# Kernel optimization log

Hardware: AMD Instinct MI355X
Metric: run time of the kernel (lower is better)

## Reference

```python
"""Hybrid streaming-encoder residual block (Hymba-style parallel head groups).

Input  x: (BATCH, SEQ, D_MODEL) float32.
Output y: (BATCH, SEQ, D_MODEL).

Per layer (Conformer macaron layout, pre-RMSNorm everywhere):
  h = h + 1/2 * SwiGLU_1(RMSNorm(h))
  h = h + W_out[ norm(FoX heads) || norm(gated short-conv channels) ]   (one combined input projection)
  h = h + 1/2 * SwiGLU_2(RMSNorm(h))
  h = RMSNorm(h)
N_META learned meta tokens are prepended before the first layer and dropped at the end.
All mixers are strictly causal per frame (forgetting attention: s <= t; depthwise conv: left-padded),
which implies chunk-causality for chunks of CHUNK frames; meta tokens lead every sequence.
"""
import jax, jax.numpy as jnp
from jax import lax
import numpy as np

D_MODEL = 1024
BATCH = 4
SEQ = 8192
DEPTH = 1

N_META = 16
D_MIX = D_MODEL
D_ATTN = D_MIX // 2
D_CONV = D_MIX - D_ATTN
ATTN_HEADS = 8
HEAD_DIM = D_ATTN // ATTN_HEADS
CONV_WIDTH = 3
D_FF = 2816
Q_BLOCK = 128
EPS = 1e-6
MIX_IN_SIZES = (D_ATTN, D_ATTN, D_ATTN, ATTN_HEADS, D_CONV, D_CONV, D_CONV)
MIX_IN_WIDTH = sum(MIX_IN_SIZES)
MIX_IN_SPLITS = tuple(int(s) for s in np.cumsum(MIX_IN_SIZES)[:-1])


def rmsnorm(x, g):
    xf = x.astype(jnp.float32)
    y = xf * lax.rsqrt(jnp.mean(xf * xf, axis=-1, keepdims=True) + EPS)
    return (y * g.astype(jnp.float32)).astype(x.dtype)


def swiglu(h, w_in, w_out):
    gate, up = jnp.split(h @ w_in, 2, axis=-1)
    return (jax.nn.silu(gate) * up) @ w_out


def forgetting_attention(q, k, v, f_logit, b_forget, q_norm, k_norm):
    """FoX: softmax(q.k/sqrt(d) + F[t] - F[s]) over s <= t, F = cumsum log sigmoid(forget logits).
    q, k, v: (b, l, D_ATTN); f_logit: (b, l, H). Returns (b, l, D_ATTN)."""
    b, l, _ = q.shape
    q = rmsnorm(q.reshape(b, l, ATTN_HEADS, HEAD_DIM), q_norm)
    k = rmsnorm(k.reshape(b, l, ATTN_HEADS, HEAD_DIM), k_norm)
    v = v.reshape(b, l, ATTN_HEADS, HEAD_DIM)
    log_f = jax.nn.log_sigmoid((f_logit + b_forget).astype(jnp.float32))
    cum = jnp.cumsum(log_f, axis=1)
    lp = -(-l // Q_BLOCK) * Q_BLOCK
    pad = lp - l
    nb = lp // Q_BLOCK
    pad4 = ((0, 0), (0, pad), (0, 0), (0, 0))
    qh = jnp.pad(q, pad4).transpose(0, 2, 1, 3).astype(jnp.float32)
    kh = jnp.pad(k, pad4).transpose(0, 2, 1, 3).astype(jnp.float32)
    vh = jnp.pad(v, pad4).transpose(0, 2, 1, 3)
    cum_h = jnp.pad(cum, ((0, 0), (0, pad), (0, 0))).transpose(0, 2, 1)
    q_blocks = qh.reshape(b, ATTN_HEADS, nb, Q_BLOCK, HEAD_DIM).transpose(2, 0, 1, 3, 4)
    cq_blocks = cum_h.reshape(b, ATTN_HEADS, nb, Q_BLOCK).transpose(2, 0, 1, 3)
    kpos = jnp.arange(lp)
    scale = HEAD_DIM ** -0.5

    def one_block(args):
        qb, cqb, blk = args
        s = jnp.einsum('bhqd,bhkd->bhqk', qb, kh) * scale \
            + cqb[..., :, None] - cum_h[..., None, :]
        qpos = blk * Q_BLOCK + jnp.arange(Q_BLOCK)
        s = jnp.where(kpos[None, :] <= qpos[:, None], s, -jnp.inf)
        p = jax.nn.softmax(s, axis=-1)
        return jnp.einsum('bhqk,bhkd->bhqd', p.astype(vh.dtype), vh)

    o = lax.map(one_block, (q_blocks, cq_blocks, jnp.arange(nb)))
    o = o.transpose(1, 0, 3, 2, 4).reshape(b, lp, D_ATTN)[:, :l]
    return o.astype(q.dtype)


def gated_short_conv(gate_b, gate_c, u, conv_w):
    """y = B * causal_depthwise_conv3(C * u); inputs (b, l, D_CONV), conv_w (CONV_WIDTH, D_CONV)."""
    z = gate_c * u
    l = z.shape[1]
    zp = jnp.pad(z, ((0, 0), (CONV_WIDTH - 1, 0), (0, 0)))
    y = sum(zp[:, i:i + l] * conv_w[i] for i in range(CONV_WIDTH))
    return gate_b * y


def token_mixing(h, w_mix_in, b_forget, q_norm, k_norm, conv_w, attn_out_norm, conv_out_norm, w_mix_out):
    proj = h @ w_mix_in
    q, k, v, f_logit, gate_b, gate_c, u = jnp.split(proj, MIX_IN_SPLITS, axis=-1)
    o_attn = forgetting_attention(q, k, v, f_logit, b_forget, q_norm, k_norm)
    o_conv = gated_short_conv(gate_b, gate_c, u, conv_w)
    merged = jnp.concatenate([rmsnorm(o_attn, attn_out_norm), rmsnorm(o_conv, conv_out_norm)], axis=-1)
    return merged @ w_mix_out


def setup_inputs(seed: int = 0) -> dict:
    key = jax.random.key(seed)
    ks = jax.random.split(key, 20)
    f32 = jnp.float32
    nrm = lambda k, shape, s: jax.random.normal(k, shape, f32) * s
    gain = lambda k, shape: 1.0 + 0.02 * jax.random.normal(k, shape, f32)
    L = DEPTH
    return {
        "x": jax.random.normal(ks[0], (BATCH, SEQ, D_MODEL), f32),
        "meta_tokens": nrm(ks[1], (N_META, D_MODEL), 1.0),
        "ffn1_norm": gain(ks[2], (L, D_MODEL)),
        "ffn1_w_in": nrm(ks[3], (L, D_MODEL, 2 * D_FF), D_MODEL ** -0.5),
        "ffn1_w_out": nrm(ks[4], (L, D_FF, D_MODEL), D_FF ** -0.5),
        "mix_norm": gain(ks[5], (L, D_MODEL)),
        "w_mix_in": nrm(ks[6], (L, D_MODEL, MIX_IN_WIDTH), D_MODEL ** -0.5),
        "b_forget": nrm(ks[7], (L, ATTN_HEADS), 0.1),
        "q_norm": gain(ks[8], (L, HEAD_DIM)),
        "k_norm": gain(ks[9], (L, HEAD_DIM)),
        "conv_w": nrm(ks[10], (L, CONV_WIDTH, D_CONV), CONV_WIDTH ** -0.5),
        "attn_out_norm": gain(ks[11], (L, D_ATTN)),
        "conv_out_norm": gain(ks[12], (L, D_CONV)),
        "w_mix_out": nrm(ks[13], (L, D_MIX, D_MODEL), D_MIX ** -0.5),
        "ffn2_norm": gain(ks[14], (L, D_MODEL)),
        "ffn2_w_in": nrm(ks[15], (L, D_MODEL, 2 * D_FF), D_MODEL ** -0.5),
        "ffn2_w_out": nrm(ks[16], (L, D_FF, D_MODEL), D_FF ** -0.5),
        "final_norm": gain(ks[17], (L, D_MODEL)),
    }


def reference(x, meta_tokens, ffn1_norm, ffn1_w_in, ffn1_w_out, mix_norm, w_mix_in, b_forget,
              q_norm, k_norm, conv_w, attn_out_norm, conv_out_norm, w_mix_out,
              ffn2_norm, ffn2_w_in, ffn2_w_out, final_norm):
    b = x.shape[0]
    meta = jnp.broadcast_to(meta_tokens[None].astype(x.dtype), (b, N_META, D_MODEL))
    h = jnp.concatenate([meta, x], axis=1)
    for i in range(DEPTH):
        h = h + 0.5 * swiglu(rmsnorm(h, ffn1_norm[i]), ffn1_w_in[i], ffn1_w_out[i])
        h = h + token_mixing(rmsnorm(h, mix_norm[i]), w_mix_in[i], b_forget[i], q_norm[i], k_norm[i],
                             conv_w[i], attn_out_norm[i], conv_out_norm[i], w_mix_out[i])
        h = h + 0.5 * swiglu(rmsnorm(h, ffn2_norm[i]), ffn2_w_in[i], ffn2_w_out[i])
        h = rmsnorm(h, final_norm[i])
    return h[:, N_META:]
```

## Files before the change

### kernel.hip

```cpp
#include <hip/hip_runtime.h>
#include <hip/hip_cooperative_groups.h>
#include <cstdio>
#include <cstdint>
#include <cmath>
namespace cg = cooperative_groups;
namespace pg8 {
#define PG8_LAS __attribute__((address_space(3)))
typedef unsigned short bf16_t;
typedef short bf16x8 __attribute__((ext_vector_type(8)));
typedef float f32x4 __attribute__((ext_vector_type(4)));
typedef unsigned u32x4 __attribute__((ext_vector_type(4)));
constexpr int BM = 256, BK = 64, HALF = 128, HTB = HALF * BK * 2  , STAGE_BYTES = 8 * HTB, NXCD = 8, WGM = 8;

__host__ __device__ __forceinline__ int lds_byte(int r, int c) { const int st = (r >> 4) * 2 + (c >> 5), rr = r & 15, cc = c & 31, ob = rr * 64 + cc * 2; return st * 1024 + (ob ^ (((ob >> 9) & 1) << 5)); }
__host__ __device__ __forceinline__ void stage_rc(int b, int& R, int& C) { const int st = b / 1024, sb = b % 1024, swz = sb ^ (((sb >> 9) & 1) << 5); R = (st >> 1) * 16 + swz / 64; C = (st & 1) * 32 + (swz % 64) / 2; }
__host__ __device__ __forceinline__ int perm32(int rho) { const int n = rho >> 4, i = rho & 15; return 8 * (i >> 2) + 4 * n + (i & 3); }

struct Unit { int pm, pn; };
struct Gemm { const bf16_t* A; const bf16_t* Bt; int M, N, K; };

struct StaticOrder {
    int nM, nN, nwg, G, c;
    __host__ __device__ void init(int M, int N, int G_, int c_) { nM = M / BM; nN = N / BM; nwg = nM * nN; G = G_; c = c_; }
    __host__ __device__ bool next(int i, Unit& u) const {
// ... 186 lines not shown
#pragma unroll
                    for (int i = 0; i < 4; ++i) { const float g = acc[ai][0][m][n][i] * rs, up = acc[ai][1][m][n][i] * rs;
                        const float sg = __builtin_amdgcn_rcpf(1.0f + __builtin_amdgcn_exp2f(-g * LOG2E)); a[n * 4 + i] = g * sg * up; }
                u32x4 w; w.x = cvtpk(a[0], a[1]); w.y = cvtpk(a[2], a[3]); w.z = cvtpk(a[4], a[5]); w.w = cvtpk(a[6], a[7]);
                *(u32x4*)(O + (size_t)row * DFF + col0) = w;
            }
    }
};

template <bool F32OUT> struct EpiResid {
    static constexpr bool PERM = true, AFTER_DRAIN = false;
    const bf16_t* res; float* out; bf16_t* hb; float* part; float alpha;
    __device__ __forceinline__ void operator()(const f32x4 (&acc)[2][2][4][2], const pg8::Unit& u, int wr, int wc, int fr, int fq) const {
        const int row0 = u.pm * 256 + wr * 64 + fr, col0 = u.pn * 256 + wc * 32 + 8 * fq;
#pragma unroll
        for (int ai = 0; ai < 2; ++ai)
#pragma unroll
            for (int m = 0; m < 4; ++m) {
                const int row = row0 + ai * 128 + m * 16;
                float ss = 0.f;
#pragma unroll
                for (int bj = 0; bj < 2; ++bj) { const int c = col0 + 128 * bj;
                    const u32x4 rb = *(const u32x4*)(res + (size_t)row * D + c);
                    const f32x4 r0 = (f32x4){bf_lo(rb.x), bf_hi(rb.x), bf_lo(rb.y), bf_hi(rb.y)}, r1 = (f32x4){bf_lo(rb.z), bf_hi(rb.z), bf_lo(rb.w), bf_hi(rb.w)};
                    const f32x4 v0 = r0 + acc[ai][bj][m][0] * alpha, v1 = r1 + acc[ai][bj][m][1] * alpha;
                    if (F32OUT) { float* op = out + (size_t)row * D + c; *(f32x4*)op = v0; *(f32x4*)(op + 4) = v1; }
                    else { u32x4 w; w.x = cvtpk(v0[0], v0[1]); w.y = cvtpk(v0[2], v0[3]); w.z = cvtpk(v1[0], v1[1]); w.w = cvtpk(v1[2], v1[3]);
                        *(u32x4*)(hb + (size_t)row * D + c) = w; }
                    ss += (v0[0] * v0[0] + v0[1] * v0[1]) + (v0[2] * v0[2] + v0[3] * v0[3]) + (v1[0] * v1[0] + v1[1] * v1[1]) + (v1[2] * v1[2] + v1[3] * v1[3]); }
                ss += __shfl_xor(ss, 16); ss += __shfl_xor(ss, 32);
                if (fq == 0) part[(size_t)row * 16 + u.pn * 4 + wc] = ss;
            }
    }
};

struct EpiMixIn {
    static constexpr bool PERM = true, AFTER_DRAIN = false;
    bf16_t *Q, *K, *V, *B, *Z; float* logfT; const float* part; const float *qn, *kn, *bfg;
    __device__ __forceinline__ void operator()(const f32x4 (&acc)[2][2][4][2], const pg8::Unit& u, int wr, int wc, int fr, int fq) const {
        const int row0 = u.pm * 256 + wr * 64 + fr, pn = u.pn;
        if (pn < 4) {
            const float* gp = (pn < 2 ? qn : kn) + 8 * fq; bf16_t* base = pn < 2 ? Q : K; const float sc = pn < 2 ? 0.125f * LOG2E : 1.0f;
            const int head = (pn & 1) * 4 + wc;
            float g[2][8];
#pragma unroll
            for (int bj = 0; bj < 2; ++bj)
#pragma unroll
                for (int i = 0; i < 8; ++i) g[bj][i] = gp[bj * 32 + i] * sc;
#pragma unroll
            for (int ai = 0; ai < 2; ++ai)
#pragma unroll
                for (int m = 0; m < 4; ++m) {
                    const int row = row0 + ai * 128 + m * 16; const float rs = row_rstd(part, row);
                    float a[2][8]; float ss = 0.f;
#pragma unroll
                    for (int bj = 0; bj < 2; ++bj)
#pragma unroll
                        for (int i = 0; i < 8; ++i) { a[bj][i] = acc[ai][bj][m][i >> 2][i & 3] * rs; ss += a[bj][i] * a[bj][i]; }
                    ss += __shfl_xor(ss, 16); ss += __shfl_xor(ss, 32);
                    const float rr = 1.0f / sqrtf(ss * (1.0f / 64.0f) + EPS);
#pragma unroll
                    for (int bj = 0; bj < 2; ++bj) { u32x4 w;
                        w.x = cvtpk(a[bj][0] * rr * g[bj][0], a[bj][1] * rr * g[bj][1]); w.y = cvtpk(a[bj][2] * rr * g[bj][2], a[bj][3] * rr * g[bj][3]);
                        w.z = cvtpk(a[bj][4] * rr * g[bj][4], a[bj][5] * rr * g[bj][5]); w.w = cvtpk(a[bj][6] * rr * g[bj][6], a[bj][7] * rr * g[bj][7]);
                        *(u32x4*)(base + (size_t)row * DH + head * 64 + bj * 32 + 8 * fq) = w; }
                }
        } else if (pn < 8) {
            bf16_t* base = pn < 6 ? V : B; const int col0 = (pn & 1) * 256 + wc * 32 + 8 * fq;
#pragma unroll
            for (int ai = 0; ai < 2; ++ai)
#pragma unroll
                for (int m = 0; m < 4; ++m) {
                    const int row = row0 + ai * 128 + m * 16; const float rs = row_rstd(part, row);
#pragma unroll
                    for (int bj = 0; bj < 2; ++bj) { const f32x4 v0 = acc[ai][bj][m][0] * rs, v1 = acc[ai][bj][m][1] * rs; u32x4 w;
                        w.x = cvtpk(v0[0], v0[1]); w.y = cvtpk(v0[2], v0[3]); w.z = cvtpk(v1[0], v1[1]); w.w = cvtpk(v1[2], v1[3]);
                        *(u32x4*)(base + (size_t)row * DH + col0 + 128 * bj) = w; }
                }
        } else if (pn < 12) {
            const int col0 = (pn - 8) * 128 + wc * 32 + 8 * fq;
#pragma unroll
            for (int ai = 0; ai < 2; ++ai)
#pragma unroll
                for (int m = 0; m < 4; ++m) {
                    const int row = row0 + ai * 128 + m * 16; const float rs = row_rstd(part, row); const float r2 = rs * rs;
                    const f32x4 v0 = acc[ai][0][m][0] * acc[ai][1][m][0] * r2, v1 = acc[ai][0][m][1] * acc[ai][1][m][1] * r2; u32x4 w;
                    w.x = cvtpk(v0[0], v0[1]); w.y = cvtpk(v0[2], v0[3]); w.z = cvtpk(v1[0], v1[1]); w.w = cvtpk(v1[2], v1[3]);
                    *(u32x4*)(Z + (size_t)row * DH + col0) = w;
                }
        }
    }
};

__device__ __forceinline__ void conv_item(const float* W, int N, int K, bf16_t* WT, int dr0, int sc0, int nvalid, const float* ks, int kb, LAS float* scr, int lane) {
    const int k0 = 64 * kb, n = lane & 31;
#pragma unroll 8
    for (int i = 0; i < 32; ++i) { const int kk = 2 * i + (lane >> 5);
        float v = 0.f; if (n < nvalid) { v = W[(size_t)(k0 + kk) * N + sc0 + n]; if (ks) v *= ks[k0 + kk]; }
        scr[kk * 33 + n] = v; }
    asm volatile("s_waitcnt lgkmcnt(0)" ::: "memory");
    const int c = lane & 7;
#pragma unroll
    for (int j = 0; j < 4; ++j) { const int nn = (lane >> 3) + 8 * j; const LAS float* s = scr + (8 * c) * 33 + nn;
        u32x4 o; o.x = cvtpk(s[0 * 33], s[1 * 33]); o.y = cvtpk(s[2 * 33], s[3 * 33]); o.z = cvtpk(s[4 * 33], s[5 * 33]); o.w = cvtpk(s[6 * 33], s[7 * 33]);
        *(u32x4*)(WT + (size_t)(dr0 + nn) * K + k0 + 8 * c) = o; }
    asm volatile("s_waitcnt lgkmcnt(0)" ::: "memory");
}

struct Args { const float* in[18]; float* out; unsigned char* ws; };
enum { I_X = 0, I_META, I_F1N, I_F1WI, I_F1WO, I_MIXN, I_WMI, I_BF, I_QN, I_KN, I_CW, I_AON, I_CON, I_WMO, I_F2N, I_F2WI, I_F2WO, I_FN };

__device__ __forceinline__ void p0_prologue(const Args& a, LAS unsigned char* lds, int gw, int NGW, int wave, int lane) {
    unsigned char* ws = a.ws;
    LAS float* scr = (LAS float*)(lds + wave * 16384);
    constexpr int I_IN = (2 * DFF / 32) * (D / 64), I_OUT = (D / 32) * (DFF / 64), I_MI = (NMI / 32) * (D / 64), I_MO = (D / 32) * (D / 64);
    constexpr int NITEMS = 2 * I_IN + 2 * I_OUT + I_MI + I_MO;
    for (int it = gw; it < NITEMS; it += NGW) {
        int r = it;
        if (r < 2 * I_IN) { const int which = r >= I_IN; r -= which * I_IN; const int nblk = 2 * DFF / 32, kb = r / nblk, dr0 = (r % nblk) * 32;
            const int pn = dr0 >> 8, within = dr0 & 255, bj = within >> 7, i0 = within & 127;
            conv_item(a.in[which ? I_F2WI : I_F1WI], 2 * DFF, D, (bf16_t*)(ws + (which ? WS_W2 : WS_W1)), dr0, bj * DFF + pn * 128 + i0, 32, a.in[which ? I_F2N : I_F1N], kb, scr, lane); continue; }
        r -= 2 * I_IN;
        if (r < 2 * I_OUT) { const int which = r >= I_OUT; r -= which * I_OUT; const int nblk = D / 32, kb = r / nblk, dr0 = (r % nblk) * 32;
            conv_item(a.in[which ? I_F2WO : I_F1WO], D, DFF, (bf16_t*)(ws + (which ? WS_W2O : WS_W1O)), dr0, dr0, 32, nullptr, kb, scr, lane); continue; }
        r -= 2 * I_OUT;
        if (r < I_MI) { const int nblk = NMI / 32, kb = r / nblk, dr0 = (r % nblk) * 32;
            const int pn = dr0 >> 8, within = dr0 & 255, bj = within >> 7, i0 = within & 127, wcw = i0 >> 5;
            int sc0, nv = 32;
            if (pn < 4) sc0 = (pn >> 1) * 512 + ((pn & 1) * 4 + wcw) * 64 + bj * 32;
            else if (pn < 6) sc0 = dr0;
            else if (pn < 8) sc0 = 1544 + (dr0 - 1536);
            else if (pn < 12) sc0 = (bj ? 2568 : 2056) + 128 * (pn - 8) + i0;
            else { sc0 = 1536; nv = (dr0 == 3072) ? 8 : 0; }
            conv_item(a.in[I_WMI], 3080, D, (bf16_t*)(ws + WS_WMI), dr0, sc0, nv, a.in[I_MIXN], kb, scr, lane); continue; }
        r -= I_MI;
        { const int nblk = D / 32, kb = r / nblk, dr0 = (r % nblk) * 32;
          const float* ks = (kb < 8) ? a.in[I_AON] : a.in[I_CON] - 512;
          conv_item(a.in[I_WMO], D, D, (bf16_t*)(ws + WS_WMO), dr0, dr0, 32, ks, kb, scr, lane); }
    }
    bf16_t* XA = (bf16_t*)(ws + WS_XA); float* part0 = (float*)(ws + WS_PART);
    for (int row = gw; row < M + 16; row += NGW) {
        const float* src = row < M ? a.in[I_X] + (size_t)row * D : a.in[I_META] + (size_t)(row - M) * D;
        f32x4 v[4]; float ss = 0.f;
#pragma unroll
        for (int j = 0; j < 4; ++j) { v[j] = ((const f32x4*)src)[lane + 64 * j]; ss += (v[j][0] * v[j][0] + v[j][1] * v[j][1]) + (v[j][2] * v[j][2] + v[j][3] * v[j][3]); }
        ss = wave_sum(ss);
#pragma unroll
        for (int j = 0; j < 4; ++j) { u32x2 w; w.x = cvtpk(v[j][0], v[j][1]); w.y = cvtpk(v[j][2], v[j][3]); *(u32x2*)(XA + (size_t)row * D + 4 * (lane + 64 * j)) = w; }
        if (lane < 16) part0[(size_t)row * 16 + lane] = lane == 0 ? ss : 0.f;
    }
}


template <int NC> __device__ __forceinline__ void mini16(const bf16_t* X, int K, const bf16_t* W, const int (&wr)[NC], f32x4 (&acc)[NC], int lane) {
    const int r = lane & 15, q = lane >> 4;
    const bf16_t* xp = X + (size_t)r * K + 8 * q;
    const bf16_t* wp[NC];
#pragma unroll
    for (int c = 0; c < NC; ++c) { wp[c] = W + (size_t)(wr[c] + r) * K + 8 * q; acc[c] = (f32x4){0.f, 0.f, 0.f, 0.f}; }
#pragma unroll 4
    for (int k = 0; k < K; k += 32) { const bf16x8 xv = *(const bf16x8*)(xp + k);
#pragma unroll
        for (int c = 0; c < NC; ++c) { const bf16x8 wv = *(const bf16x8*)(wp[c] + k); acc[c] = __builtin_amdgcn_mfma_f32_16x16x32_bf16(wv, xv, acc[c], 0, 0, 0); } }
}
__device__ __forceinline__ float log_sigmoid(float x) { return fminf(x, 0.f) - __logf(1.0f + __expf(-fabsf(x))); }
__device__ __forceinline__ float meta_rstd(const float* mpart, int tok) {
    const f32x4* p = (const f32x4*)(mpart + tok * 64); f32x4 s = p[0];
#pragma unroll
    for (int i = 1; i < 16; ++i) s += p[i];
    return 1.0f / sqrtf(((s[0] + s[1]) + (s[2] + s[3])) * (1.0f / 1024.0f) + EPS);
}
__device__ __forceinline__ void meta_up(const bf16_t* XA, const bf16_t* W1, bf16_t* ACT, const float* part0, int item, int lane) {
    const int j0 = item * 16, ng = 256 * (j0 >> 7) + (j0 & 127); const int wr[2] = {ng, ng + 128}; f32x4 acc[2];
    mini16<2>(XA + (size_t)M * D, D, W1, wr, acc, lane);
    const int tok = lane & 15, nq = lane >> 4; const float rs = row_rstd(part0, M + tok); float a[4];
#pragma unroll
    for (int i = 0; i < 4; ++i) { const float g = acc[0][i] * rs, up = acc[1][i] * rs; a[i] = g * __builtin_amdgcn_rcpf(1.0f + __builtin_amdgcn_exp2f(-g * LOG2E)) * up; }
    u32x2 w; w.x = cvtpk(a[0], a[1]); w.y = cvtpk(a[2], a[3]); *(u32x2*)(ACT + (size_t)(M + tok) * DFF + j0 + 4 * nq) = w;
}
__device__ __forceinline__ void meta_down(const bf16_t* ACT, const bf16_t* W1O, const float* meta, bf16_t* XA, float* mpart, int item, int lane) {
    const int c0 = item * 16; const int wr[1] = {c0}; f32x4 acc[1];
    mini16<1>(ACT + (size_t)M * DFF, DFF, W1O, wr, acc, lane);
    const int tok = lane & 15, nq = lane >> 4; const f32x4 r = *(const f32x4*)(meta + (size_t)tok * D + c0 + 4 * nq); const f32x4 v = r + acc[0] * 0.5f;
    u32x2 w; w.x = cvtpk(v[0], v[1]); w.y = cvtpk(v[2], v[3]); *(u32x2*)(XA + (size_t)(M + tok) * D + c0 + 4 * nq) = w;
    float ss = (v[0] * v[0] + v[1] * v[1]) + (v[2] * v[2] + v[3] * v[3]); ss += __shfl_xor(ss, 16); ss += __shfl_xor(ss, 32);
    if (nq == 0) mpart[tok * 64 + item] = ss;
}
__device__ __forceinline__ void meta_mix(const bf16_t* XA, const bf16_t* WMI, bf16_t* K, bf16_t* V, bf16_t* Z, float* logfT, const float* mpart, const float* kn, const float* bfg, int item, int lane) {
    int wr[4];
    if (item < 8) { const int pn = 2 + (item >> 2), wc = item & 3;
#pragma unroll
        for (int c = 0; c < 4; ++c) wr[c] = 256 * pn + 128 * (c >> 1) + 32 * wc + 16 * (c & 1); }
    else if (item < 16) {
#pragma unroll
        for (int c = 0; c < 4; ++c) wr[c] = 1024 + (item - 8) * 64 + 16 * c; }
    else if (item < 32) { const int ch0 = (item - 16) * 32; wr[0] = 2048 + 256 * (ch0 >> 7) + (ch0 & 127); wr[1] = wr[0] + 16; wr[2] = wr[0] + 128; wr[3] = wr[1] + 128; }
    else { wr[0] = 3072; wr[1] = 3072; wr[2] = 3072; wr[3] = 3072; }
    f32x4 acc[4];
    mini16<4>(XA + (size_t)M * D, D, WMI, wr, acc, lane);
    const int tok = lane & 15, nq = lane >> 4; const float rs = meta_rstd(mpart, tok); const size_t row = (size_t)M + tok;
    if (item < 8) { float ss = 0.f;
#pragma unroll
        for (int c = 0; c < 4; ++c) { acc[c] = acc[c] * rs; ss += (acc[c][0] * acc[c][0] + acc[c][1] * acc[c][1]) + (acc[c][2] * acc[c][2] + acc[c][3] * acc[c][3]); }
        ss += __shfl_xor(ss, 16); ss += __shfl_xor(ss, 32); const float rr = 1.0f / sqrtf(ss * (1.0f / 64.0f) + EPS);
#pragma unroll
        for (int c = 0; c < 4; ++c) { const f32x4 g = *(const f32x4*)(kn + 16 * c + 4 * nq); const f32x4 v = acc[c] * rr * g; u32x2 w; w.x = cvtpk(v[0], v[1]); w.y = cvtpk(v[2], v[3]);
            *(u32x2*)(K + row * DH + item * 64 + 16 * c + 4 * nq) = w; } }
    else if (item < 16) {
#pragma unroll
        for (int c = 0; c < 4; ++c) { const f32x4 v = acc[c] * rs; u32x2 w; w.x = cvtpk(v[0], v[1]); w.y = cvtpk(v[2], v[3]); *(u32x2*)(V + row * DH + (item - 8) * 64 + 16 * c + 4 * nq) = w; } }
    else if (item < 32) { const float r2 = rs * rs;
#pragma unroll
        for (int c = 0; c < 2; ++c) { const f32x4 v = acc[c] * acc[2 + c] * r2; u32x2 w; w.x = cvtpk(v[0], v[1]); w.y = cvtpk(v[2], v[3]); *(u32x2*)(Z + row * DH + (item - 16) * 32 + 16 * c + 4 * nq) = w; } }
    else if (nq < 2) {
#pragma unroll
        for (int i = 0; i < 4; ++i) { const int h = 4 * nq + i; logfT[(size_t)h * MP + row] = log_sigmoid(acc[0][i] * rs + bfg[h]); } }
}
__device__ __forceinline__ void flog_rows(const bf16_t* XA, const bf16_t* WMI, float* logfT, const float* part1, const float* bfg, int item, int lane) {
    const int row0 = item * 16; const int wr[1] = {3072}; f32x4 acc[1];
    mini16<1>(XA + (size_t)row0 * D, D, WMI, wr, acc, lane);
    const int tok = lane & 15, nq = lane >> 4; const float rs = row_rstd(part1, row0 + tok);
    if (nq < 2) {
#pragma unroll
        for (int i = 0; i < 4; ++i) { const int h = 4 * nq + i; logfT[(size_t)h * MP + row0 + tok] = log_sigmoid(acc[0][i] * rs + bfg[h]); } }
}

struct MixP { const bf16_t *Q, *K, *V, *B, *Z; const float* logfT; const float* cw; bf16_t* out; float thresh; };

__device__ __forceinline__ void mixer_unit(const MixP& p, int b, int t0, LAS unsigned char* lds, int wave, int lane) {
    const int r32 = lane & 31, hi = lane >> 5, h = wave;
    LAS float* sc = (LAS float*)lds + wave * 64;
    LAS float* ssq = (LAS float*)(lds + 4096);
    const size_t rowq = (size_t)b * SEQ + t0;
    bf16x8 qf[4];
    { const bf16_t* qp = p.Q + (rowq + r32) * DH + h * 64 + 8 * hi;
#pragma unroll
      for (int ks = 0; ks < 4; ++ks) qf[ks] = *(const bf16x8*)(qp + 16 * ks); }
    float mrun = -INFINITY, l = 0.f; f32x16 o0, o1;
#pragma unroll
    for (int r = 0; r < 16; ++r) { o0[r] = 0.f; o1[r] = 0.f; }
    const int jd = t0 >> 6, T0 = jd << 6;
    float base = 0.f;
    for (int j = jd; j >= -1; --j) {
        if (j < jd && base < -p.thresh) break;
        const int nvalid = j >= 0 ? 64 : 16;
        const size_t krow0 = j >= 0 ? (size_t)b * SEQ + 64 * j : (size_t)M;
        const float Lv = lane < nvalid ? p.logfT[(size_t)h * MP + krow0 + lane] * LOG2E : 0.f;
        float P = Lv;
#pragma unroll
        for (int o = 1; o < 64; o <<= 1) { const float t = __shfl_up(P, o); if (lane >= o) P += t; }
        const float tot = __int_as_float(__builtin_amdgcn_readlane(__float_as_int(P), 63));
        const float p31 = __int_as_float(__builtin_amdgcn_readlane(__float_as_int(P), 31));
        const float bj = (j == jd) ? ((t0 > T0) ? p31 : 0.f) : base + tot;
        sc[lane] = bj - P; base = bj;
        f32x16 s0, s1;
#pragma unroll
        for (int r = 0; r < 16; ++r) { s0[r] = 0.f; s1[r] = 0.f; }
        { const bf16_t* kp = p.K + (krow0 + r32) * DH + h * 64 + 8 * hi;
#pragma unroll
          for (int ks = 0; ks < 4; ++ks) { const bf16x8 k0 = *(const bf16x8*)(kp + 16 * ks), k1 = *(const bf16x8*)(kp + 32 * DH + 16 * ks);
              s0 = __builtin_amdgcn_mfma_f32_32x32x16_bf16(k0, qf[ks], s0, 0, 0, 0); s1 = __builtin_amdgcn_mfma_f32_32x32x16_bf16(k1, qf[ks], s1, 0, 0, 0); } }
        asm volatile("s_waitcnt lgkmcnt(0)" ::: "memory");
#pragma unroll
        for (int g = 0; g < 4; ++g) { const f32x4 b0 = *(const LAS f32x4*)(sc + 8 * g + 4 * hi), b1 = *(const LAS f32x4*)(sc + 32 + 8 * g + 4 * hi);
#pragma unroll
            for (int i = 0; i < 4; ++i) { s0[4 * g + i] += b0[i]; s1[4 * g + i] += b1[i]; } }
        if (j == jd) { const int qa = t0 + r32 - T0;
#pragma unroll
            for (int r = 0; r < 16; ++r) { const int key = (r & 3) + 8 * (r >> 2) + 4 * hi; if (key > qa) s0[r] = -INFINITY; if (key + 32 > qa) s1[r] = -INFINITY; } }
        if (j < 0) {
#pragma unroll
            for (int r = 0; r < 16; ++r) { const int key = (r & 3) + 8 * (r >> 2) + 4 * hi; if (key >= 16) s0[r] = -INFINITY; s1[r] = -INFINITY; } }
        float mt = fmaxf(s0[0], s1[0]);
#pragma unroll
        for (int r = 1; r < 16; ++r) mt = fmaxf(mt, fmaxf(s0[r], s1[r]));
        mt = fmaxf(mt, __shfl_xor(mt, 32));
        const float mn = fmaxf(mrun, mt), al = __builtin_amdgcn_exp2f(mrun - mn); mrun = mn;
        float ps = 0.f;
#pragma unroll
        for (int r = 0; r < 16; ++r) { s0[r] = __builtin_amdgcn_exp2f(s0[r] - mn); s1[r] = __builtin_amdgcn_exp2f(s1[r] - mn); ps += s0[r] + s1[r]; }
        l = l * al + ps;
#pragma unroll
        for (int r = 0; r < 16; ++r) { o0[r] *= al; o1[r] *= al; }
#pragma unroll
        for (int g4 = 0; g4 < 4; ++g4) {
            if (j < 0 && g4 > 0) break;
            const int sub = g4 & 1; u32x4 pw;
            if (g4 < 2) { pw.x = cvtpk(s0[8 * sub + 0], s0[8 * sub + 1]); pw.y = cvtpk(s0[8 * sub + 2], s0[8 * sub + 3]); pw.z = cvtpk(s0[8 * sub + 4], s0[8 * sub + 5]); pw.w = cvtpk(s0[8 * sub + 6], s0[8 * sub + 7]); }
            else        { pw.x = cvtpk(s1[8 * sub + 0], s1[8 * sub + 1]); pw.y = cvtpk(s1[8 * sub + 2], s1[8 * sub + 3]); pw.z = cvtpk(s1[8 * sub + 4], s1[8 * sub + 5]); pw.w = cvtpk(s1[8 * sub + 6], s1[8 * sub + 7]); }
            const bf16x8 pf = __builtin_bit_cast(bf16x8, pw);
            const bf16_t* vp = p.V + (krow0 + 16 * g4 + 4 * hi) * DH + h * 64 + r32;
            bf16x8 v0, v1;
#pragma unroll
            for (int i = 0; i < 4; ++i) { v0[i] = (short)vp[i * DH]; v0[4 + i] = (short)vp[(8 + i) * DH]; v1[i] = (short)vp[i * DH + 32]; v1[4 + i] = (short)vp[(8 + i) * DH + 32]; }
            o0 = __builtin_amdgcn_mfma_f32_32x32x16_bf16(v0, pf, o0, 0, 0, 0); o1 = __builtin_amdgcn_mfma_f32_32x32x16_bf16(v1, pf, o1, 0, 0, 0);
        }
    }
    l += __shfl_xor(l, 32);
    const float inv = 1.0f / l; float ss = 0.f;
#pragma unroll
    for (int r = 0; r < 16; ++r) { o0[r] *= inv; o1[r] *= inv; ss += o0[r] * o0[r] + o1[r] * o1[r]; }
    ss += __shfl_xor(ss, 32);
    if (hi == 0) ssq[r32 * 8 + h] = ss;
    { const int c0 = lane * 8;
      float w0[8], w1[8], w2[8];
#pragma unroll
      for (int i = 0; i < 8; ++i) { w0[i] = p.cw[c0 + i]; w1[i] = p.cw[DH + c0 + i]; w2[i] = p.cw[2 * DH + c0 + i]; }
#pragma unroll 1
      for (int rr = 0; rr < 4; ++rr) { const int t = t0 + wave + 8 * rr; const size_t row = (size_t)b * SEQ + t;
          const size_t row1 = t >= 1 ? row - 1 : (size_t)M + 15, row2 = t >= 2 ? row - 2 : (size_t)M + 14 + t;
          const u32x4 z0 = *(const u32x4*)(p.Z + row * DH + c0), z1 = *(const u32x4*)(p.Z + row1 * DH + c0), z2 = *(const u32x4*)(p.Z + row2 * DH + c0), bv = *(const u32x4*)(p.B + row * DH + c0);
          float y[8]; float s2 = 0.f;
#pragma unroll
          for (int i = 0; i < 4; ++i) {
              y[2 * i] = bf_lo(bv[i]) * (w0[2 * i] * bf_lo(z2[i]) + w1[2 * i] * bf_lo(z1[i]) + w2[2 * i] * bf_lo(z0[i]));
              y[2 * i + 1] = bf_hi(bv[i]) * (w0[2 * i + 1] * bf_hi(z2[i]) + w1[2 * i + 1] * bf_hi(z1[i]) + w2[2 * i + 1] * bf_hi(z0[i]));
              s2 += y[2 * i] * y[2 * i] + y[2 * i + 1] * y[2 * i + 1]; }
          s2 = wave_sum(s2); const float rs = 1.0f / sqrtf(s2 * (1.0f / 512.0f) + EPS);
          u32x4 w; w.x = cvtpk(y[0] * rs, y[1] * rs); w.y = cvtpk(y[2] * rs, y[3] * rs); w.z = cvtpk(y[4] * rs, y[5] * rs); w.w = cvtpk(y[6] * rs, y[7] * rs);
          *(u32x4*)(p.out + row * D + DH + c0) = w; } }
    __syncthreads();
    { const f32x4 a = *(const LAS f32x4*)(ssq + r32 * 8), c = *(const LAS f32x4*)(ssq + r32 * 8 + 4);
      const float tot = ((a[0] + a[1]) + (a[2] + a[3])) + ((c[0] + c[1]) + (c[2] + c[3]));
      const float rs = 1.0f / sqrtf(tot * (1.0f / 512.0f) + EPS);
      bf16_t* op = p.out + (rowq + r32) * D + h * 64 + 4 * hi;
#pragma unroll
      for (int g = 0; g < 4; ++g) { u32x2 w;
          w.x = cvtpk(o0[4 * g] * rs, o0[4 * g + 1] * rs); w.y = cvtpk(o0[4 * g + 2] * rs, o0[4 * g + 3] * rs); *(u32x2*)(op + 8 * g) = w;
          w.x = cvtpk(o1[4 * g] * rs, o1[4 * g + 1] * rs); w.y = cvtpk(o1[4 * g + 2] * rs, o1[4 * g + 3] * rs); *(u32x2*)(op + 32 + 8 * g) = w; } }
    __syncthreads();
}

#define RLX_AGENT __ATOMIC_RELAXED, __HIP_MEMORY_SCOPE_AGENT
#define XB_TMO      128
#define XB_XCNT(j)  (256  + 64 * (j))
#define XB_XSUB(j)  (1280 + 64 * (j))
#define XB_XGEN(j)  (2304 + 64 * (j))
#define XB_TOP      3328
#define XB_TOPGEN   3392
#define XCD_BAR_WORDS 3456
#define XB_SPIN_CAP (1u << 18)

__device__ __forceinline__ unsigned xb_ld(unsigned* p)              { return __hip_atomic_load(p, __ATOMIC_RELAXED, __HIP_MEMORY_SCOPE_AGENT); }
__device__ __forceinline__ unsigned xb_add(unsigned* p, unsigned v) { return __hip_atomic_fetch_add(p, v, __ATOMIC_RELAXED, __HIP_MEMORY_SCOPE_AGENT); }
__device__ __forceinline__ unsigned xb_xcc_id() { return (unsigned)__builtin_amdgcn_s_getreg((3 << 11) | 20) & 0xFu; }
#define XB_SPIN(cond, bar) do { unsigned _sp = 0; while (cond) { __builtin_amdgcn_s_sleep(1); \
    if ((++_sp & 255u) == 0u) { if (xb_ld(&(bar)[XB_TMO])) break; if (_sp > XB_SPIN_CAP) { atomicAdd(&(bar)[XB_TMO], 1u); break; } } } } while (0)

struct XcdBarrier {
    unsigned* bar; unsigned x;
    volatile LAS unsigned* st;
};

__device__ __forceinline__ XcdBarrier xcd_barrier_post(unsigned* bar, volatile LAS unsigned* st) {
    XcdBarrier b; b.bar = bar; b.x = xb_xcc_id(); b.st = st;
    if (threadIdx.x == 0) (void)xb_add(&bar[XB_XCNT(b.x)], 1u);
    return b;
}
__device__ __forceinline__ void xcd_barrier_complete(unsigned* bar, unsigned x, unsigned& nloc, unsigned& nx) {
    const unsigned G = gridDim.x * gridDim.y * gridDim.z;
    unsigned sum, cnt, mine, sp = 0u;
    for (;;) {
        sum = 0u; cnt = 0u; mine = 0u;
#pragma unroll
        for (unsigned j = 0; j < 16; ++j) { const unsigned c = xb_ld(&bar[XB_XCNT(j)]); sum += c; cnt += (c > 0u) ? 1u : 0u; mine = (j == x) ? c : mine; }
        if (sum == G) break;
        __builtin_amdgcn_s_sleep(1);
        if ((++sp & 255u) == 0u) { if (xb_ld(&bar[XB_TMO])) break; if (sp > XB_SPIN_CAP) { atomicAdd(&bar[XB_TMO], 1u); break; } }
    }
    nloc = mine > 0u ? mine : 1u; nx = cnt > 0u ? cnt : 1u;
}

__device__ __forceinline__ void xcd_barrier(const XcdBarrier& b) {
    asm volatile("s_waitcnt vmcnt(0)" ::: "memory");
    __syncthreads();
    if (threadIdx.x == 0) {
        unsigned* bar = b.bar;
        __builtin_amdgcn_s_waitcnt(0);
        unsigned nloc = b.st[0], nx = b.st[1];
        if (nloc == 0u) { xcd_barrier_complete(bar, b.x, nloc, nx); b.st[0] = nloc; b.st[1] = nx; }
        const unsigned old = xb_add(&bar[XB_XSUB(b.x)], 1u);
        const unsigned gen = old / nloc;
        if (old + 1u == (gen + 1u) * nloc) {
            __builtin_amdgcn_fence(__ATOMIC_RELEASE, "agent");
            asm volatile("s_waitcnt vmcnt(0)" ::: "memory");
            const unsigned og = xb_add(&bar[XB_TOP], 1u);
            const unsigned tg = og / nx;
            if (og + 1u == (tg + 1u) * nx) xb_add(&bar[XB_TOPGEN], 1u);
            else XB_SPIN(xb_ld(&bar[XB_TOPGEN]) == tg, bar);
            __builtin_amdgcn_fence(__ATOMIC_ACQUIRE, "agent");
            xb_add(&bar[XB_XGEN(b.x)], 1u);
            asm volatile("s_waitcnt vmcnt(0)" ::: "memory");
        } else {
            XB_SPIN(xb_ld(&bar[XB_XGEN(b.x)]) == gen, bar);
            __builtin_amdgcn_fence(__ATOMIC_ACQUIRE, "agent");
            asm volatile("s_waitcnt vmcnt(0)" ::: "memory");
        }
    }
    __syncthreads();
}

__global__ void __launch_bounds__(NWAVES * 64, 2) fwd_mega(Args a) {
    extern __shared__ __attribute__((aligned(16))) unsigned char lds_raw[];
    LAS unsigned char* lds = (LAS unsigned char*)lds_raw;
    cg::grid_group grid = cg::this_grid();
    const int tid = threadIdx.x, lane = tid & 63, wave = __builtin_amdgcn_readfirstlane(tid >> 6);
    const int G = gridDim.x, bx = blockIdx.x;
    const int vcu = (G % 8 == 0) ? (bx % 8) * (G / 8) + bx / 8 : bx;
    const int gw = vcu * NWAVES + wave, NGW = G * NWAVES;
    unsigned char* ws = a.ws;
    bf16_t *W1 = (bf16_t*)(ws + WS_W1), *W1O = (bf16_t*)(ws + WS_W1O), *WMI = (bf16_t*)(ws + WS_WMI), *WMO = (bf16_t*)(ws + WS_WMO), *W2 = (bf16_t*)(ws + WS_W2), *W2O = (bf16_t*)(ws + WS_W2O);
    bf16_t *XA = (bf16_t*)(ws + WS_XA), *XB = (bf16_t*)(ws + WS_XB), *ACT = (bf16_t*)(ws + WS_ACT);
    bf16_t *Qb = ACT, *Kb = (bf16_t*)(ws + WS_ACT + QKV_STRIDE), *Vb = (bf16_t*)(ws + WS_ACT + 2 * QKV_STRIDE), *Bb = (bf16_t*)(ws + WS_ACT + 3 * QKV_STRIDE), *Zb = (bf16_t*)(ws + WS_ACT + 4 * QKV_STRIDE);
    float *part0 = (float*)(ws + WS_PART), *part1 = (float*)(ws + WS_PART + PART_STRIDE), *part2 = (float*)(ws + WS_PART + 2 * PART_STRIDE), *part3 = (float*)(ws + WS_PART + 3 * PART_STRIDE);
    float *logfT = (float*)(ws + WS_LOGF), *mpart = (float*)(ws + WS_RESM);

    volatile LAS unsigned* bst = (volatile LAS unsigned*)(lds + 131072 + 64);
    if (tid < 2) bst[tid] = 0u;
    unsigned* barw = (unsigned*)(ws + WS_CTL);
    if (bx == 0) for (int i = tid; i < XCD_BAR_WORDS; i += NWAVES * 64) __hip_atomic_store(barw + i, 0u, __ATOMIC_RELAXED, __HIP_MEMORY_SCOPE_AGENT);
    __syncthreads();
    p0_prologue(a, lds, gw, NGW, wave, lane);
    grid.sync();
    const XcdBarrier bar = xcd_barrier_post(barw, bst);
    if (gw < 176) meta_up(XA, W1, ACT, part0, gw, lane);
    { pg8::Gemm g{XA, W1, M, 2 * DFF, D}; pg8::StaticOrder S; S.init(M, 2 * DFF, G, bx); EpiSwiGLU E{ACT, part0};
      pg8::gemm_phase<EpiSwiGLU, pg8::StaticOrder, true, true>(lds, g, S, E); }
    xcd_barrier(bar);
    if (gw < 64) meta_down(ACT, W1O, a.in[I_META], XA, mpart, gw, lane);
    { pg8::Gemm g{ACT, W1O, M, D, DFF}; pg8::StaticOrder S; S.init(M, D, G, bx); EpiResid<false> E{XA, nullptr, XA, part1, 0.5f};
      pg8::gemm_phase<EpiResid<false>, pg8::StaticOrder, true, true>(lds, g, S, E); }
    xcd_barrier(bar);
    if (gw < 33) meta_mix(XA, WMI, Kb, Vb, Zb, logfT, mpart, a.in[I_KN], a.in[I_BF], gw, lane);
    for (int it = gw; it < M / 16; it += NGW) flog_rows(XA, WMI, logfT, part1, a.in[I_BF], it, lane);
    { pg8::Gemm g{XA, WMI, M, 3072, D}; pg8::StaticOrder S; S.init(M, 3072, G, bx); EpiMixIn E{Qb, Kb, Vb, Bb, Zb, logfT, part1, a.in[I_QN], a.in[I_KN], a.in[I_BF]};
      pg8::gemm_phase<EpiMixIn, pg8::StaticOrder, true, true>(lds, g, S, E); }
    xcd_barrier(bar);
    { float gq = fabsf(a.in[I_QN][lane]), gk = fabsf(a.in[I_KN][lane]);
#pragma unroll
      for (int o = 1; o < 64; o <<= 1) { gq = fmaxf(gq, __shfl_xor(gq, o)); gk = fmaxf(gk, __shfl_xor(gk, o)); }
      MixP mp{Qb, Kb, Vb, Bb, Zb, logfT, a.in[I_CW], XB, 2.0f * (8.0f * gq * gk * LOG2E * 1.05f) + 170.0f};
      constexpr int NU = M / 32;
      for (int u = vcu; u < NU; u += G) { const int b = u / (SEQ / 32), t0 = (u % (SEQ / 32)) * 32; mixer_unit(mp, b, t0, lds, wave, lane); } }
    xcd_barrier(bar);
    { pg8::Gemm g{XB, WMO, M, D, D}; pg8::StaticOrder S; S.init(M, D, G, bx); EpiResid<false> E{XA, nullptr, XA, part2, 1.0f};
      pg8::gemm_phase<EpiResid<false>, pg8::StaticOrder, true, true>(lds, g, S, E); }
    xcd_barrier(bar);
    { pg8::Gemm g{XA, W2, M, 2 * DFF, D}; pg8::StaticOrder S; S.init(M, 2 * DFF, G, bx); EpiSwiGLU E{ACT, part2};
      pg8::gemm_phase<EpiSwiGLU, pg8::StaticOrder, true, true>(lds, g, S, E); }
    xcd_barrier(bar);
    { pg8::Gemm g{ACT, W2O, M, D, DFF}; pg8::StaticOrder S; S.init(M, D, G, bx); EpiResid<true> E{XA, a.out, nullptr, part3, 0.5f};
      pg8::gemm_phase<EpiResid<true>, pg8::StaticOrder, true, true>(lds, g, S, E); }
    xcd_barrier(bar);
    { const float* gfn = a.in[I_FN]; f32x4 gv[4];
#pragma unroll
      for (int j = 0; j < 4; ++j) gv[j] = ((const f32x4*)gfn)[lane + 64 * j];
      for (int row = gw; row < M; row += NGW) { const float rs = row_rstd(part3, row); f32x4* rp = (f32x4*)(a.out + (size_t)row * D);
#pragma unroll
          for (int j = 0; j < 4; ++j) { f32x4 v = rp[lane + 64 * j]; rp[lane + 64 * j] = v * rs * gv[j]; } } }
}

extern "C" void kernel_launch(void* const* d_in, const int* in_sizes, int n_in, void* d_out, int out_size, void* d_ws, size_t ws_size, hipStream_t stream) {
    static int grid = 0;
    if (grid == 0) {
        if (n_in != 18 || in_sizes[0] != M * D || out_size != M * D || ws_size < WS_END) { fprintf(stderr, "kernel_launch: unexpected shapes (n_in %d, in0 %d, out %d, ws %zu < %zu)\n", n_in, n_in > 0 ? in_sizes[0] : -1, out_size, ws_size, (size_t)WS_END); grid = -1; return; }
        int dev = 0, cus = 0, per_cu = 0;
        if (hipGetDevice(&dev) != hipSuccess || hipDeviceGetAttribute(&cus, hipDeviceAttributeMultiprocessorCount, dev) != hipSuccess) { grid = -1; return; }
        if (hipFuncSetAttribute((const void*)fwd_mega, hipFuncAttributeMaxDynamicSharedMemorySize, LDS_BYTES) != hipSuccess) { fprintf(stderr, "kernel_launch: hipFuncSetAttribute failed\n"); grid = -1; return; }
        if (hipOccupancyMaxActiveBlocksPerMultiprocessor(&per_cu, (const void*)fwd_mega, NWAVES * 64, LDS_BYTES) != hipSuccess || per_cu < 1) { fprintf(stderr, "kernel_launch: occupancy query gave %d\n", per_cu); (void)hipGetLastError(); grid = -1; return; }
        grid = cus * per_cu;
    }
    if (grid < 0) return;
    Args a{};
    for (int i = 0; i < 18; ++i) a.in[i] = (const float*)d_in[i];
    a.out = (float*)d_out; a.ws = (unsigned char*)d_ws;
    void* args[] = {&a};
    const hipError_t e = hipLaunchCooperativeKernel((const void*)fwd_mega, dim3(grid), dim3(NWAVES * 64), args, LDS_BYTES, stream);
    if (e != hipSuccess) fprintf(stderr, "kernel_launch: cooperative launch failed: %s (grid %d)\n", hipGetErrorString(e), grid);
}
```

Measured before the change: 1.643 ms.

## Split meta/forget-logit mini-GEMMs across workgroup waves and store final residual as bf16

The small meta-token and forget-logit projections used to run one item per wave. They now split the K dimension across the eight waves of a workgroup and reduce the partial sums through LDS, with a workgroup-level batched forget-logit routine that covers 128 rows at a time. The last down-projection epilogue now writes the residual back to the bf16 XA buffer instead of fp32 output, and the final norm reads bf16 and writes fp32. This shortens the serial per-wave mini-GEMM latency and cuts fp32 traffic. In exchange it adds __syncthreads/LDS reductions, leaves some waves idle, and rounds the pre-final-norm residual to bf16.

```diff
diff --git a/kernel.hip b/kernel.hip
--- a/kernel.hip
+++ b/kernel.hip
@@ -362,16 +362,27 @@
 }
 
 
-template <int NC> __device__ __forceinline__ void mini16(const bf16_t* X, int K, const bf16_t* W, const int (&wr)[NC], f32x4 (&acc)[NC], int lane) {
+template <int NC, int K> __device__ __forceinline__ void mini16(const bf16_t* X, const bf16_t* W, const int (&wr)[NC], f32x4 (&acc)[NC], LAS unsigned char* lds, int wave, int lane) {
+    constexpr int KW = K / 8; static_assert(KW % 32 == 0, "K split");
     const int r = lane & 15, q = lane >> 4;
-    const bf16_t* xp = X + (size_t)r * K + 8 * q;
+    const bf16_t* xp = X + (size_t)r * K + wave * KW + 8 * q;
     const bf16_t* wp[NC];
 #pragma unroll
-    for (int c = 0; c < NC; ++c) { wp[c] = W + (size_t)(wr[c] + r) * K + 8 * q; acc[c] = (f32x4){0.f, 0.f, 0.f, 0.f}; }
-#pragma unroll 4
-    for (int k = 0; k < K; k += 32) { const bf16x8 xv = *(const bf16x8*)(xp + k);
+    for (int c = 0; c < NC; ++c) { wp[c] = W + (size_t)(wr[c] + r) * K + wave * KW + 8 * q; acc[c] = (f32x4){0.f, 0.f, 0.f, 0.f}; }
+#pragma unroll
+    for (int k = 0; k < KW; k += 32) { const bf16x8 xv = *(const bf16x8*)(xp + k);
 #pragma unroll
         for (int c = 0; c < NC; ++c) { const bf16x8 wv = *(const bf16x8*)(wp[c] + k); acc[c] = __builtin_amdgcn_mfma_f32_16x16x32_bf16(wv, xv, acc[c], 0, 0, 0); } }
+    LAS f32x4* P = (LAS f32x4*)lds;
+#pragma unroll
+    for (int c = 0; c < NC; ++c) P[(wave * NC + c) * 64 + lane] = acc[c];
+    __syncthreads();
+#pragma unroll
+    for (int c = 0; c < NC; ++c) { f32x4 s = P[c * 64 + lane];
+#pragma unroll
+        for (int w = 1; w < 8; ++w) s += P[(w * NC + c) * 64 + lane];
+        acc[c] = s; }
+    __syncthreads();
 }
 __device__ __forceinline__ float log_sigmoid(float x) { return fminf(x, 0.f) - __logf(1.0f + __expf(-fabsf(x))); }
 __device__ __forceinline__ float meta_rstd(const float* mpart, int tok) {
@@ -380,23 +391,25 @@
     for (int i = 1; i < 16; ++i) s += p[i];
     return 1.0f / sqrtf(((s[0] + s[1]) + (s[2] + s[3])) * (1.0f / 1024.0f) + EPS);
 }
-__device__ __forceinline__ void meta_up(const bf16_t* XA, const bf16_t* W1, bf16_t* ACT, const float* part0, int item, int lane) {
+__device__ __forceinline__ void meta_up(const bf16_t* XA, const bf16_t* W1, bf16_t* ACT, const float* part0, int item, LAS unsigned char* lds, int wave, int lane) {
     const int j0 = item * 16, ng = 256 * (j0 >> 7) + (j0 & 127); const int wr[2] = {ng, ng + 128}; f32x4 acc[2];
-    mini16<2>(XA + (size_t)M * D, D, W1, wr, acc, lane);
+    mini16<2, D>(XA + (size_t)M * D, W1, wr, acc, lds, wave, lane);
+    if (wave != 0) return;
     const int tok = lane & 15, nq = lane >> 4; const float rs = row_rstd(part0, M + tok); float a[4];
 #pragma unroll
     for (int i = 0; i < 4; ++i) { const float g = acc[0][i] * rs, up = acc[1][i] * rs; a[i] = g * __builtin_amdgcn_rcpf(1.0f + __builtin_amdgcn_exp2f(-g * LOG2E)) * up; }
     u32x2 w; w.x = cvtpk(a[0], a[1]); w.y = cvtpk(a[2], a[3]); *(u32x2*)(ACT + (size_t)(M + tok) * DFF + j0 + 4 * nq) = w;
 }
-__device__ __forceinline__ void meta_down(const bf16_t* ACT, const bf16_t* W1O, const float* meta, bf16_t* XA, float* mpart, int item, int lane) {
+__device__ __forceinline__ void meta_down(const bf16_t* ACT, const bf16_t* W1O, const float* meta, bf16_t* XA, float* mpart, int item, LAS unsigned char* lds, int wave, int lane) {
     const int c0 = item * 16; const int wr[1] = {c0}; f32x4 acc[1];
-    mini16<1>(ACT + (size_t)M * DFF, DFF, W1O, wr, acc, lane);
+    mini16<1, DFF>(ACT + (size_t)M * DFF, W1O, wr, acc, lds, wave, lane);
+    if (wave != 0) return;
     const int tok = lane & 15, nq = lane >> 4; const f32x4 r = *(const f32x4*)(meta + (size_t)tok * D + c0 + 4 * nq); const f32x4 v = r + acc[0] * 0.5f;
     u32x2 w; w.x = cvtpk(v[0], v[1]); w.y = cvtpk(v[2], v[3]); *(u32x2*)(XA + (size_t)(M + tok) * D + c0 + 4 * nq) = w;
     float ss = (v[0] * v[0] + v[1] * v[1]) + (v[2] * v[2] + v[3] * v[3]); ss += __shfl_xor(ss, 16); ss += __shfl_xor(ss, 32);
     if (nq == 0) mpart[tok * 64 + item] = ss;
 }
-__device__ __forceinline__ void meta_mix(const bf16_t* XA, const bf16_t* WMI, bf16_t* K, bf16_t* V, bf16_t* Z, float* logfT, const float* mpart, const float* kn, const float* bfg, int item, int lane) {
+__device__ __forceinline__ void meta_mix(const bf16_t* XA, const bf16_t* WMI, bf16_t* K, bf16_t* V, bf16_t* Z, float* logfT, const float* mpart, const float* kn, const float* bfg, int item, LAS unsigned char* lds, int wave, int lane) {
     int wr[4];
     if (item < 8) { const int pn = 2 + (item >> 2), wc = item & 3;
 #pragma unroll
@@ -407,7 +420,8 @@
     else if (item < 32) { const int ch0 = (item - 16) * 32; wr[0] = 2048 + 256 * (ch0 >> 7) + (ch0 & 127); wr[1] = wr[0] + 16; wr[2] = wr[0] + 128; wr[3] = wr[1] + 128; }
     else { wr[0] = 3072; wr[1] = 3072; wr[2] = 3072; wr[3] = 3072; }
     f32x4 acc[4];
-    mini16<4>(XA + (size_t)M * D, D, WMI, wr, acc, lane);
+    mini16<4, D>(XA + (size_t)M * D, WMI, wr, acc, lds, wave, lane);
+    if (wave != 0) return;
     const int tok = lane & 15, nq = lane >> 4; const float rs = meta_rstd(mpart, tok); const size_t row = (size_t)M + tok;
     if (item < 8) { float ss = 0.f;
 #pragma unroll
@@ -426,13 +440,27 @@
 #pragma unroll
         for (int i = 0; i < 4; ++i) { const int h = 4 * nq + i; logfT[(size_t)h * MP + row] = log_sigmoid(acc[0][i] * rs + bfg[h]); } }
 }
-__device__ __forceinline__ void flog_rows(const bf16_t* XA, const bf16_t* WMI, float* logfT, const float* part1, const float* bfg, int item, int lane) {
-    const int row0 = item * 16; const int wr[1] = {3072}; f32x4 acc[1];
-    mini16<1>(XA + (size_t)row0 * D, D, WMI, wr, acc, lane);
-    const int tok = lane & 15, nq = lane >> 4; const float rs = row_rstd(part1, row0 + tok);
+__device__ __forceinline__ void flog_wg(const bf16_t* XA, const bf16_t* WMI, float* logfT, const float* part1, const float* bfg, int rowbase, LAS unsigned char* lds, int wave, int lane) {
+    const int r = lane & 15, q = lane >> 4;
+    const bf16_t* wp = WMI + (size_t)(3072 + r) * D + wave * 128 + 8 * q;
+    bf16x8 wv[4];
+#pragma unroll
+    for (int s = 0; s < 4; ++s) wv[s] = *(const bf16x8*)(wp + 32 * s);
+    LAS f32x4* P = (LAS f32x4*)lds;
+#pragma unroll
+    for (int g = 0; g < 8; ++g) { const bf16_t* xp = XA + (size_t)(rowbase + 16 * g + r) * D + wave * 128 + 8 * q; f32x4 acc = (f32x4){0.f, 0.f, 0.f, 0.f};
+#pragma unroll
+        for (int s = 0; s < 4; ++s) acc = __builtin_amdgcn_mfma_f32_16x16x32_bf16(wv[s], *(const bf16x8*)(xp + 32 * s), acc, 0, 0, 0);
+        P[(wave * 8 + g) * 64 + lane] = acc; }
+    __syncthreads();
+    f32x4 s = P[wave * 64 + lane];
+#pragma unroll
+    for (int w = 1; w < 8; ++w) s += P[(w * 8 + wave) * 64 + lane];
+    const int tok = lane & 15, nq = lane >> 4, row = rowbase + 16 * wave + tok; const float rs = row_rstd(part1, row);
     if (nq < 2) {
 #pragma unroll
-        for (int i = 0; i < 4; ++i) { const int h = 4 * nq + i; logfT[(size_t)h * MP + row0 + tok] = log_sigmoid(acc[0][i] * rs + bfg[h]); } }
+        for (int i = 0; i < 4; ++i) { const int h = 4 * nq + i; logfT[(size_t)h * MP + row] = log_sigmoid(s[i] * rs + bfg[h]); } }
+    __syncthreads();
 }
 
 struct MixP { const bf16_t *Q, *K, *V, *B, *Z; const float* logfT; const float* cw; bf16_t* out; float thresh; };
@@ -633,16 +661,16 @@
     p0_prologue(a, lds, gw, NGW, wave, lane);
     grid.sync();
     const XcdBarrier bar = xcd_barrier_post(barw, bst);
-    if (gw < 176) meta_up(XA, W1, ACT, part0, gw, lane);
+    if (vcu < 176) meta_up(XA, W1, ACT, part0, vcu, lds, wave, lane);
     { pg8::Gemm g{XA, W1, M, 2 * DFF, D}; pg8::StaticOrder S; S.init(M, 2 * DFF, G, bx); EpiSwiGLU E{ACT, part0};
       pg8::gemm_phase<EpiSwiGLU, pg8::StaticOrder, true, true>(lds, g, S, E); }
     xcd_barrier(bar);
-    if (gw < 64) meta_down(ACT, W1O, a.in[I_META], XA, mpart, gw, lane);
+    if (vcu < 64) meta_down(ACT, W1O, a.in[I_META], XA, mpart, vcu, lds, wave, lane);
     { pg8::Gemm g{ACT, W1O, M, D, DFF}; pg8::StaticOrder S; S.init(M, D, G, bx); EpiResid<false> E{XA, nullptr, XA, part1, 0.5f};
       pg8::gemm_phase<EpiResid<false>, pg8::StaticOrder, true, true>(lds, g, S, E); }
     xcd_barrier(bar);
-    if (gw < 33) meta_mix(XA, WMI, Kb, Vb, Zb, logfT, mpart, a.in[I_KN], a.in[I_BF], gw, lane);
-    for (int it = gw; it < M / 16; it += NGW) flog_rows(XA, WMI, logfT, part1, a.in[I_BF], it, lane);
+    if (vcu < 33) meta_mix(XA, WMI, Kb, Vb, Zb, logfT, mpart, a.in[I_KN], a.in[I_BF], vcu, lds, wave, lane);
+    for (int it = vcu; it < M / 128; it += G) flog_wg(XA, WMI, logfT, part1, a.in[I_BF], it * 128, lds, wave, lane);
     { pg8::Gemm g{XA, WMI, M, 3072, D}; pg8::StaticOrder S; S.init(M, 3072, G, bx); EpiMixIn E{Qb, Kb, Vb, Bb, Zb, logfT, part1, a.in[I_QN], a.in[I_KN], a.in[I_BF]};
       pg8::gemm_phase<EpiMixIn, pg8::StaticOrder, true, true>(lds, g, S, E); }
     xcd_barrier(bar);
@@ -659,15 +687,15 @@
     { pg8::Gemm g{XA, W2, M, 2 * DFF, D}; pg8::StaticOrder S; S.init(M, 2 * DFF, G, bx); EpiSwiGLU E{ACT, part2};
       pg8::gemm_phase<EpiSwiGLU, pg8::StaticOrder, true, true>(lds, g, S, E); }
     xcd_barrier(bar);
-    { pg8::Gemm g{ACT, W2O, M, D, DFF}; pg8::StaticOrder S; S.init(M, D, G, bx); EpiResid<true> E{XA, a.out, nullptr, part3, 0.5f};
-      pg8::gemm_phase<EpiResid<true>, pg8::StaticOrder, true, true>(lds, g, S, E); }
+    { pg8::Gemm g{ACT, W2O, M, D, DFF}; pg8::StaticOrder S; S.init(M, D, G, bx); EpiResid<false> E{XA, nullptr, XA, part3, 0.5f};
+      pg8::gemm_phase<EpiResid<false>, pg8::StaticOrder, true, true>(lds, g, S, E); }
     xcd_barrier(bar);
     { const float* gfn = a.in[I_FN]; f32x4 gv[4];
 #pragma unroll
       for (int j = 0; j < 4; ++j) gv[j] = ((const f32x4*)gfn)[lane + 64 * j];
-      for (int row = gw; row < M; row += NGW) { const float rs = row_rstd(part3, row); f32x4* rp = (f32x4*)(a.out + (size_t)row * D);
-#pragma unroll
-          for (int j = 0; j < 4; ++j) { f32x4 v = rp[lane + 64 * j]; rp[lane + 64 * j] = v * rs * gv[j]; } } }
+      for (int row = gw; row < M; row += NGW) { const float rs = row_rstd(part3, row); f32x4* rp = (f32x4*)(a.out + (size_t)row * D); const u32x2* hp = (const u32x2*)(XA + (size_t)row * D);
+#pragma unroll
+          for (int j = 0; j < 4; ++j) { const u32x2 hv = hp[lane + 64 * j]; const f32x4 v = (f32x4){bf_lo(hv.x), bf_hi(hv.x), bf_lo(hv.y), bf_hi(hv.y)}; rp[lane + 64 * j] = v * rs * gv[j]; } } }
 }
 
 extern "C" void kernel_launch(void* const* d_in, const int* in_sizes, int n_in, void* d_out, int out_size, void* d_ws, size_t ws_size, hipStream_t stream) {
```

Result: faster. 1.554 ms (-5.4%).
